# Optimization experiments

Hardware: AMD Instinct MI355X
Metric: run time of the kernel (lower is better)

Reference implementation:

```python
import math
import jax, jax.numpy as jnp
from jax import lax

D_MODEL = 1024
BATCH = 4
SEQ = 8192
DEPTH = 1

MIX_WIDTH = D_MODEL
SSD_WIDTH = MIX_WIDTH // 2
SSD_HEAD_DIM = 64
SSD_HEADS = SSD_WIDTH // SSD_HEAD_DIM
SSD_GROUPS = 2
SSD_HEADS_PER_GROUP = SSD_HEADS // SSD_GROUPS
D_STATE = 128
CONV_K = 5
CHUNK = 128
ATTN_WIDTH = MIX_WIDTH - SSD_WIDTH
HEAD_DIM = 64
ATTN_HEADS = ATTN_WIDTH // HEAD_DIM
ATTN_KV_HEADS = 2
Q_PER_KV = ATTN_HEADS // ATTN_KV_HEADS
WINDOW = 128
BLOCK = 128
ROPE_DIMS = HEAD_DIM // 4
ROPE_THETA = 500000.0
D_FF = 2816
N_MOD = 9
EPS = 1e-6
DT_MIN = 0.001
DT_MAX = 0.1
A_MIN = 1.0
A_MAX = 16.0

CONV_DIM = SSD_WIDTH + 2 * SSD_GROUPS * D_STATE
N_DT = 2 * SSD_HEADS
KV_WIDTH = ATTN_KV_HEADS * HEAD_DIM
S_Z = SSD_WIDTH
S_XBC = S_Z + CONV_DIM
S_DT = S_XBC + N_DT
S_Q = S_DT + ATTN_WIDTH
S_K = S_Q + KV_WIDTH
IN_WIDTH = S_K + KV_WIDTH


def _rms(t):
    tf = t.astype(jnp.float32)
    return tf * lax.rsqrt(jnp.mean(tf * tf, axis=-1, keepdims=True) + EPS)


def _ada_norm(h, gain, shift, scale):
    return _rms(h) * gain * (1.0 + scale) + shift


def _swiglu(u, wg, wu, wd):
    return (jax.nn.silu(u @ wg) * (u @ wu)) @ wd


def _ssd_chunked(xs, dt, a, bm, cm, strict):
    b_, s_, g, r, p = xs.shape
    n = bm.shape[-1]
    nc = s_ // CHUNK
    da = (dt * a).reshape(b_, nc, CHUNK, g, r)
    xdt = (xs * dt[..., None]).reshape(b_, nc, CHUNK, g, r, p)
    bc = bm.reshape(b_, nc, CHUNK, g, n)
    cc = cm.reshape(b_, nc, CHUNK, g, n)
    cs = jnp.cumsum(jnp.moveaxis(da, (1, 2), (3, 4)), axis=-1)
    seg = cs[..., :, None] - cs[..., None, :]
    mask = jnp.tril(jnp.ones((CHUNK, CHUNK), dtype=bool), k=-1 if strict else 0)
    lmat = jnp.exp(jnp.where(mask, seg, -jnp.inf))
    cb = jnp.einsum('bclgn,bcsgn->bgcls', cc, bc)
    y_diag = jnp.einsum('bgcls,bgrcls,bcsgrp->bclgrp', cb, lmat, xdt)
    decay_states = jnp.exp(cs[..., -1:] - cs)
    states = jnp.einsum('bclgn,bgrcl,bclgrp->bcgrpn', bc, decay_states, xdt)
    chunk_decay = jnp.exp(cs[..., -1])

    def step(hstate, inp):
        st, dec = inp
        return hstate * dec[..., None, None] + st, hstate

    h0 = jnp.zeros((b_, g, r, p, n), jnp.float32)
    _, h_in = lax.scan(step, h0, (jnp.moveaxis(states, 1, 0), jnp.moveaxis(chunk_decay, -1, 0)))
    h_in = jnp.moveaxis(h_in, 0, 1)
    y_off = jnp.einsum('bclgn,bcgrpn,bgrcl->bclgrp', cc, h_in, jnp.exp(cs))
    return (y_diag + y_off).reshape(b_, s_, g, r, p)


def _partial_rope(t, positions):
    half = ROPE_DIMS // 2
    inv = ROPE_THETA ** (-jnp.arange(half, dtype=jnp.float32) * 2.0 / ROPE_DIMS)
    ang = positions.astype(jnp.float32)[:, :, None, None] * inv
    cos, sin = jnp.cos(ang), jnp.sin(ang)
    t1, t2, rest = t[..., :half], t[..., half:ROPE_DIMS], t[..., ROPE_DIMS:]
    return jnp.concatenate([t1 * cos - t2 * sin, t2 * cos + t1 * sin, rest], axis=-1)


def _window_attention(q, k, v, sink_logit):
    b_, s_ = q.shape[:2]
    nb = s_ // BLOCK
    qb = q.reshape(b_, nb, BLOCK, ATTN_KV_HEADS, Q_PER_KV, HEAD_DIM)

    def band(t):
        tp = jnp.pad(t, ((0, 0), (BLOCK, BLOCK), (0, 0), (0, 0)))
        tp = tp.reshape(b_, nb + 2, BLOCK, ATTN_KV_HEADS, HEAD_DIM)
        return jnp.concatenate([tp[:, :-2], tp[:, 1:-1], tp[:, 2:]], axis=2)

    kb, vb = band(k), band(v)
    scores = jnp.einsum('bnqkgd,bnjkd->bnkgqj', qb, kb) * (HEAD_DIM ** -0.5)
    qi = jnp.arange(nb)[:, None] * BLOCK + jnp.arange(BLOCK)[None, :]
    kj = jnp.arange(nb)[:, None] * BLOCK - BLOCK + jnp.arange(3 * BLOCK)[None, :]
    valid = (jnp.abs(qi[:, :, None] - kj[:, None, :]) <= WINDOW) & ((kj >= 0) & (kj < s_))[:, None, :]
    scores = jnp.where(valid[None, :, None, None], scores.astype(jnp.float32), -jnp.inf)
    sink = sink_logit.astype(jnp.float32).reshape(ATTN_KV_HEADS, Q_PER_KV)[:, :, None, None]
    m = jnp.maximum(jnp.max(scores, axis=-1, keepdims=True), sink)
    pr = jnp.exp(scores - m)
    denom = jnp.sum(pr, axis=-1, keepdims=True) + jnp.exp(sink - m)
    out = jnp.einsum('bnkgqj,bnjkd->bnqkgd', pr / denom, vb)
    return out.reshape(b_, s_, ATTN_WIDTH)


def _token_mix(u, positions, w_in, conv_w, conv_b, dt_bias, a_log, d_skip, ssd_norm_w,
               q_norm_w, k_norm_w, sink_logit, w_out):
    b_, s_, _ = u.shape
    proj = u @ w_in
    z, xbc, dt_raw, q, k, v = jnp.split(proj, [S_Z, S_XBC, S_DT, S_Q, S_K], axis=-1)
    pad = CONV_K // 2
    xbc = lax.conv_general_dilated(xbc, conv_w.astype(xbc.dtype)[:, None, :], (1,), [(pad, pad)],
                                   dimension_numbers=('NWC', 'WIO', 'NWC'),
                                   feature_group_count=CONV_DIM) + conv_b
    xbc = jax.nn.silu(xbc)
    xs, bm, cm = jnp.split(xbc, [SSD_WIDTH, SSD_WIDTH + SSD_GROUPS * D_STATE], axis=-1)
    xs = xs.reshape(b_, s_, SSD_GROUPS, SSD_HEADS_PER_GROUP, SSD_HEAD_DIM)
    bm = bm.reshape(b_, s_, SSD_GROUPS, D_STATE)
    cm = cm.reshape(b_, s_, SSD_GROUPS, D_STATE)
    dt = jax.nn.softplus(dt_raw.reshape(b_, s_, 2, SSD_GROUPS, SSD_HEADS_PER_GROUP)
                         + dt_bias.reshape(2, SSD_GROUPS, SSD_HEADS_PER_GROUP))
    a = -jnp.exp(a_log.astype(jnp.float32)).reshape(2, SSD_GROUPS, SSD_HEADS_PER_GROUP)
    y_fwd = _ssd_chunked(xs, dt[:, :, 0], a[0], bm, cm, strict=False)
    flip = lambda t: jnp.flip(t, axis=1)
    y_bwd = flip(_ssd_chunked(flip(xs), flip(dt[:, :, 1]), a[1], flip(bm), flip(cm), strict=True))
    y = y_fwd + y_bwd + xs * d_skip.reshape(SSD_GROUPS, SSD_HEADS_PER_GROUP)[:, :, None]
    y = y.reshape(b_, s_, SSD_WIDTH) * jax.nn.silu(z)
    y_ssd = _rms(y) * ssd_norm_w
    q = q.reshape(b_, s_, ATTN_HEADS, HEAD_DIM)
    k = k.reshape(b_, s_, ATTN_KV_HEADS, HEAD_DIM)
    v = v.reshape(b_, s_, ATTN_KV_HEADS, HEAD_DIM)
    q = _partial_rope(_rms(q) * q_norm_w, positions)
    k = _partial_rope(_rms(k) * k_norm_w, positions)
    q = q.reshape(b_, s_, ATTN_KV_HEADS, Q_PER_KV, HEAD_DIM)
    y_attn = _window_attention(q, k, v, sink_logit)
    return jnp.concatenate([y_ssd, y_attn], axis=-1) @ w_out


def setup_inputs(seed: int = 0) -> dict:
    key = jax.random.key(seed)
    ks = jax.random.split(key, 24)
    f32 = jnp.float32
    L = DEPTH

    def nrm(k, shape, s):
        return jax.random.normal(k, shape, f32) * s

    x = nrm(ks[0], (BATCH, SEQ, D_MODEL), 1.0)
    c = nrm(ks[1], (BATCH, D_MODEL), 1.0)
    positions = jnp.tile(jnp.arange(SEQ, dtype=jnp.int32)[None, :], (BATCH, 1))
    w_ada = nrm(ks[2], (L, D_MODEL, N_MOD * D_MODEL), 0.5 * D_MODEL ** -0.5)
    b_ada = nrm(ks[3], (L, N_MOD * D_MODEL), 0.01)
    norm_ffn1 = 1.0 + nrm(ks[4], (L, D_MODEL), 0.01)
    ffn1_wg = nrm(ks[5], (L, D_MODEL, D_FF), D_MODEL ** -0.5)
    ffn1_wu = nrm(ks[6], (L, D_MODEL, D_FF), D_MODEL ** -0.5)
    ffn1_wd = nrm(ks[7], (L, D_FF, D_MODEL), D_FF ** -0.5)
    norm_mix = 1.0 + nrm(ks[8], (L, D_MODEL), 0.01)
    w_in = nrm(ks[9], (L, D_MODEL, IN_WIDTH), D_MODEL ** -0.5)
    conv_w = nrm(ks[10], (L, CONV_K, CONV_DIM), CONV_K ** -0.5)
    conv_b = nrm(ks[11], (L, CONV_DIM), 0.01)
    dt0 = jnp.exp(jax.random.uniform(ks[12], (L, 2, SSD_HEADS), f32, math.log(DT_MIN), math.log(DT_MAX)))
    dt_bias = dt0 + jnp.log(-jnp.expm1(-dt0))
    a_log = jnp.log(jax.random.uniform(ks[13], (L, 2, SSD_HEADS), f32, A_MIN, A_MAX))
    d_skip = 1.0 + nrm(ks[14], (L, SSD_HEADS), 0.01)
    ssd_norm_w = 1.0 + nrm(ks[15], (L, SSD_WIDTH), 0.01)
    q_norm_w = 1.0 + nrm(ks[16], (L, HEAD_DIM), 0.01)
    k_norm_w = 1.0 + nrm(ks[17], (L, HEAD_DIM), 0.01)
    sink_logit = nrm(ks[18], (L, ATTN_HEADS), 0.5)
    w_out = nrm(ks[19], (L, MIX_WIDTH, D_MODEL), MIX_WIDTH ** -0.5)
    norm_ffn2 = 1.0 + nrm(ks[20], (L, D_MODEL), 0.01)
    ffn2_wg = nrm(ks[21], (L, D_MODEL, D_FF), D_MODEL ** -0.5)
    ffn2_wu = nrm(ks[22], (L, D_MODEL, D_FF), D_MODEL ** -0.5)
    ffn2_wd = nrm(ks[23], (L, D_FF, D_MODEL), D_FF ** -0.5)
    return {"x": x, "c": c, "positions": positions, "w_ada": w_ada, "b_ada": b_ada,
            "norm_ffn1": norm_ffn1, "ffn1_wg": ffn1_wg, "ffn1_wu": ffn1_wu, "ffn1_wd": ffn1_wd,
            "norm_mix": norm_mix, "w_in": w_in, "conv_w": conv_w, "conv_b": conv_b,
            "dt_bias": dt_bias, "a_log": a_log, "d_skip": d_skip, "ssd_norm_w": ssd_norm_w,
            "q_norm_w": q_norm_w, "k_norm_w": k_norm_w, "sink_logit": sink_logit, "w_out": w_out,
            "norm_ffn2": norm_ffn2, "ffn2_wg": ffn2_wg, "ffn2_wu": ffn2_wu, "ffn2_wd": ffn2_wd}


def reference(x, c, positions, w_ada, b_ada, norm_ffn1, ffn1_wg, ffn1_wu, ffn1_wd, norm_mix,
              w_in, conv_w, conv_b, dt_bias, a_log, d_skip, ssd_norm_w, q_norm_w, k_norm_w,
              sink_logit, w_out, norm_ffn2, ffn2_wg, ffn2_wu, ffn2_wd):
    h = x.astype(jnp.float32)
    cs = jax.nn.silu(c.astype(jnp.float32))
    b_ = c.shape[0]
    for l in range(DEPTH):
        mod = (cs @ w_ada[l] + b_ada[l]).reshape(b_, N_MOD, 1, D_MODEL)
        sh1, sc1, g1, sh2, sc2, g2, sh3, sc3, g3 = [mod[:, i] for i in range(N_MOD)]
        h = h + 0.5 * (1.0 + g1) * _swiglu(_ada_norm(h, norm_ffn1[l], sh1, sc1),
                                           ffn1_wg[l], ffn1_wu[l], ffn1_wd[l])
        u = _ada_norm(h, norm_mix[l], sh2, sc2)
        h = h + (1.0 + g2) * _token_mix(u, positions, w_in[l], conv_w[l], conv_b[l], dt_bias[l],
                                        a_log[l], d_skip[l], ssd_norm_w[l], q_norm_w[l],
                                        k_norm_w[l], sink_logit[l], w_out[l])
        h = h + 0.5 * (1.0 + g3) * _swiglu(_ada_norm(h, norm_ffn2[l], sh3, sc3),
                                           ffn2_wg[l], ffn2_wu[l], ffn2_wd[l])
    return h.astype(x.dtype)
```

## Files before the change

### kernel.hip

```cpp
#include <hip/hip_runtime.h>
#include <hip/hip_cooperative_groups.h>
#include <cstdio>
#include <cstdint>
namespace cg = cooperative_groups;
namespace pg8 {
#define PG8_LAS __attribute__((address_space(3)))
typedef unsigned short bf16_t;
typedef short bf16x8 __attribute__((ext_vector_type(8)));
typedef float f32x4 __attribute__((ext_vector_type(4)));
typedef unsigned u32x4 __attribute__((ext_vector_type(4)));
constexpr int BM = 256, BK = 64, HALF = 128, HTB = HALF * BK * 2  , STAGE_BYTES = 8 * HTB, NXCD = 8, WGM = 2;

__host__ __device__ __forceinline__ int lds_byte(int r, int c) { const int st = (r >> 4) * 2 + (c >> 5), rr = r & 15, cc = c & 31, ob = rr * 64 + cc * 2; return st * 1024 + (ob ^ (((ob >> 9) & 1) << 5)); }
__host__ __device__ __forceinline__ void stage_rc(int b, int& R, int& C) { const int st = b / 1024, sb = b % 1024, swz = sb ^ (((sb >> 9) & 1) << 5); R = (st >> 1) * 16 + swz / 64; C = (st & 1) * 32 + (swz % 64) / 2; }
__host__ __device__ __forceinline__ int perm32(int rho) { const int n = rho >> 4, i = rho & 15; return 8 * (i >> 2) + 4 * n + (i & 3); }

struct Unit { int pm, pn; };
struct Gemm { const bf16_t* A; const bf16_t* Bt; int M, N, K; size_t bstep; int pmb; };

struct StaticOrder {
    int nM, nN, nwg, G, c, wgm;
    __host__ __device__ void init(int M, int N, int G_, int c_, int wgm_ = WGM) { nM = M / BM; nN = N / BM; nwg = nM * nN; G = G_; c = c_; wgm = wgm_; }
    __host__ __device__ bool next(int i, Unit& u) const {
        const long L = (long)i * G + c; if (L >= nwg) return false;
// ... 344 lines not shown
        if (r < I_D)  { transpose_item<0>(A.wd2, DFF, D, A.WD2, scr, r, F.lane); continue; } r -= I_D;
        transpose_item<0>(A.wout, D, D, A.WOUT, scr, r, F.lane);
    }
    constexpr int NCG = NMOD / 64, NKS = D / 64;
    for (int it = gw; it < NCG * NKS; it += NGW) {
        const int cgp = it % NCG, ks = it / NCG, n = cgp * 64 + F.lane, k0 = ks * 64;
        float s[4], acc[4] = {0.f, 0.f, 0.f, 0.f};
#pragma unroll
        for (int b = 0; b < 4; ++b) s[b] = silu_f(A.c[b * D + k0 + F.lane]);
        const float* wp = A.wada + (size_t)k0 * NMOD + n;
#pragma unroll 32
        for (int kk = 0; kk < 64; ++kk) { const float w = wp[(size_t)kk * NMOD];
#pragma unroll
            for (int b = 0; b < 4; ++b) acc[b] += w * __uint_as_float(__builtin_amdgcn_readlane(__float_as_uint(s[b]), kk)); }
        const float bias = ks == 0 ? A.bada[n] : 0.f;
#pragma unroll
        for (int b = 0; b < 4; ++b) __hip_atomic_fetch_add(A.mod + b * NMOD + n, acc[b] + bias, __ATOMIC_RELAXED, __HIP_MEMORY_SCOPE_AGENT);
    }
}

template <int MAP>
__device__ __forceinline__ void scale_item(const float* W, int K, int N, bf16* WB, size_t copy_stride, const float* gain, const float* mod, int i_shift, int i_scale, float* sW, int sw_stride, LAS float* scr, int item, int lane) {
    const int nblk = (N + 31) / 32, kb = item / nblk, nb = item % nblk, k0 = 64 * kb, n0 = 32 * nb;
    const int nn = n0 + (lane & 31);
#pragma unroll
    for (int i = 0; i < 32; ++i) { const int kk = 2 * i + (lane >> 5); scr[kk * 33 + (lane & 31)] = nn < N ? W[(size_t)(k0 + kk) * N + nn] : 0.f; }
    float gsv[4], shv[4];
    { const float gn = gain[k0 + lane];
#pragma unroll
      for (int b = 0; b < 4; ++b) { gsv[b] = gn * (1.0f + mod[b * NMOD + i_scale * D + k0 + lane]); shv[b] = mod[b * NMOD + i_shift * D + k0 + lane]; } }
    LDS_WAIT(); asm volatile("" ::: "memory");
    { float acc[4] = {0.f, 0.f, 0.f, 0.f};
#pragma unroll 16
      for (int kk = 0; kk < 64; ++kk) { const float w = scr[kk * 33 + (lane & 31)];
#pragma unroll
          for (int b = 0; b < 4; ++b) acc[b] += w * __uint_as_float(__builtin_amdgcn_readlane(__float_as_uint(shv[b]), kk)); }
      if (lane < 32 && nn < N) {
#pragma unroll
          for (int b = 0; b < 4; ++b) __hip_atomic_fetch_add(sW + b * sw_stride + map_row<MAP>(nn), acc[b], __ATOMIC_RELAXED, __HIP_MEMORY_SCOPE_AGENT); } }
    const int c = lane & 7;
#pragma unroll
    for (int b = 0; b < 4; ++b) {
        float gk[8];
#pragma unroll
        for (int jj = 0; jj < 8; ++jj) gk[jj] = __shfl(gsv[b], 8 * c + jj);
#pragma unroll
        for (int j = 0; j < 4; ++j) { const int n = (lane >> 3) + 8 * j; const LAS float* s = scr + (8 * c) * 33 + n;
            v4u o; o.x = pk2(s[0 * 33] * gk[0], s[1 * 33] * gk[1]); o.y = pk2(s[2 * 33] * gk[2], s[3 * 33] * gk[3]); o.z = pk2(s[4 * 33] * gk[4], s[5 * 33] * gk[5]); o.w = pk2(s[6 * 33] * gk[6], s[7 * 33] * gk[7]);
            if (n0 + n < N) *(v4u*)(WB + b * copy_stride + (size_t)map_row<MAP>(n0 + n) * K + k0 + 8 * c) = o; }
    }
    LDS_WAIT(); asm volatile("" ::: "memory");
}
struct PrepArgs { const float *win, *wg2, *wu2, *gain2, *gain3, *mod; bf16 *WINB, *WGU2B; float *sW2, *sW3; };
__device__ __forceinline__ void prep_phase(const Frame& F, const PrepArgs& A) {
    LAS float* scr = (LAS float*)(F.lds + F.wave * 16384);
    const int gw = F.vcu * NWAVES + F.wave, NGW = F.G * NWAVES;
    constexpr int I_GU = (D / 64) * (DFF / 32), I_IN = (D / 64) * ((IN_WIDTH + 31) / 32);
    for (int it = gw; it < 2 * I_GU + I_IN; it += NGW) {
        int r = it;
        if (r < I_IN) { scale_item<3>(A.win, D, IN_WIDTH, A.WINB, (size_t)NPROJ_PAD * D, A.gain2, A.mod, 3, 4, A.sW2, NPROJ_PAD, scr, r, F.lane); continue; } r -= I_IN;
        if (r < I_GU) { scale_item<1>(A.wg2, D, DFF, A.WGU2B, (size_t)NGU * D, A.gain3, A.mod, 6, 7, A.sW3, NGU, scr, r, F.lane); continue; } r -= I_GU;
        scale_item<2>(A.wu2, D, DFF, A.WGU2B, (size_t)NGU * D, A.gain3, A.mod, 6, 7, A.sW3, NGU, scr, r, F.lane);
    }
    { const int gt = (F.vcu * NTHR + F.tid), NT = F.G * NTHR; v4u z = {0u, 0u, 0u, 0u}; constexpr int PER = (NPROJ_PAD - IN_WIDTH) * D / 8;
      for (int i = gt; i < 4 * PER; i += NT) { const int b = i / PER, j = i % PER; *(v4u*)(A.WINB + (size_t)b * NPROJ_PAD * D + (size_t)IN_WIDTH * D + (size_t)j * 8) = z; } }
}

template <bool IN_BF16>
__device__ __forceinline__ void norm_phase(const Frame& F, const void* xin_, const float* gain, const float* mod, int i_shift, int i_scale, bf16* U) {
    const int gw = F.vcu * NWAVES + F.wave, NGW = F.G * NWAVES;
    for (int m0 = gw * 16; m0 < M; m0 += NGW * 16) {
        const int b = m0 / SEQ;
        f32x4 gs[4], sh[4];
#pragma unroll
        for (int j = 0; j < 4; ++j) { const int col = 4 * F.lane + 256 * j;
            const f32x4 g = *(const f32x4*)(gain + col), sc = *(const f32x4*)(mod + b * NMOD + i_scale * D + col);
            gs[j] = g * (sc + 1.0f); sh[j] = *(const f32x4*)(mod + b * NMOD + i_shift * D + col); }
        for (int r4 = 0; r4 < 16; r4 += 4) {
            f32x4 v[4][4]; float s[4];
#pragma unroll
            for (int q = 0; q < 4; ++q) {
                if (IN_BF16) { const v2u* xr = (const v2u*)((const bf16*)xin_ + (size_t)(m0 + r4 + q) * D) + F.lane;
#pragma unroll
                    for (int j = 0; j < 4; ++j) { const v2u w = xr[64 * j]; v[q][j] = (f32x4){bf_lo(w.x), bf_hi(w.x), bf_lo(w.y), bf_hi(w.y)}; } }
                else { const f32x4* xr = (const f32x4*)((const float*)xin_ + (size_t)(m0 + r4 + q) * D) + F.lane;
#pragma unroll
                    for (int j = 0; j < 4; ++j) v[q][j] = xr[64 * j]; } }
#pragma unroll
            for (int q = 0; q < 4; ++q) { s[q] = 0.f;
#pragma unroll
                for (int j = 0; j < 4; ++j) s[q] += (v[q][j].x * v[q][j].x + v[q][j].y * v[q][j].y) + (v[q][j].z * v[q][j].z + v[q][j].w * v[q][j].w); }
#pragma unroll
            for (int o = 1; o < 64; o <<= 1) {
#pragma unroll
                for (int q = 0; q < 4; ++q) s[q] += __shfl_xor(s[q], o); }
#pragma unroll
            for (int q = 0; q < 4; ++q) {
                const float rstd = rsqrtf(s[q] * (1.f / D) + EPS);
                v2u* o8 = (v2u*)(U + (size_t)(m0 + r4 + q) * D) + F.lane;
#pragma unroll
                for (int j = 0; j < 4; ++j) { const f32x4 o = v[q][j] * rstd * gs[j] + sh[j]; v2u w; w.x = pk2(o.x, o.y); w.y = pk2(o.z, o.w); o8[64 * j] = w; }
            }
        }
    }
}
typedef GAS unsigned gu32;
#define RLX_AGENT __ATOMIC_RELAXED, __HIP_MEMORY_SCOPE_AGENT
#define XB_TMO      128
#define XB_XCNT(j)  (256  + 64 * (j))
#define XB_XSUB(j)  (1280 + 64 * (j))
#define XB_XGEN(j)  (2304 + 64 * (j))
#define XB_TOP      3328
#define XB_TOPGEN   3392
#define XCD_BAR_WORDS 3456
#define XB_SPIN_CAP (1u << 18)

__device__ __forceinline__ unsigned xb_ld(unsigned* p)              { return __hip_atomic_load(p, __ATOMIC_RELAXED, __HIP_MEMORY_SCOPE_AGENT); }
__device__ __forceinline__ unsigned xb_add(unsigned* p, unsigned v) { return __hip_atomic_fetch_add(p, v, __ATOMIC_RELAXED, __HIP_MEMORY_SCOPE_AGENT); }
__device__ __forceinline__ unsigned xb_xcc_id() { return (unsigned)__builtin_amdgcn_s_getreg((3 << 11) | 20) & 0xFu; }
#define XB_SPIN(cond, bar) do { unsigned _sp = 0; while (cond) { __builtin_amdgcn_s_sleep(1); \
    if ((++_sp & 255u) == 0u) { if (xb_ld(&(bar)[XB_TMO])) break; if (_sp > XB_SPIN_CAP) { atomicAdd(&(bar)[XB_TMO], 1u); break; } } } } while (0)

struct XcdBarrier {
    unsigned* bar; unsigned x;
    volatile LAS unsigned* st;
};

__device__ __forceinline__ XcdBarrier xcd_barrier_post(unsigned* bar, volatile LAS unsigned* st) {
    XcdBarrier b; b.bar = bar; b.x = xb_xcc_id(); b.st = st;
    if (threadIdx.x == 0) (void)xb_add(&bar[XB_XCNT(b.x)], 1u);
    return b;
}
__device__ __forceinline__ void xcd_barrier_complete(unsigned* bar, unsigned x, unsigned& nloc, unsigned& nx) {
    const unsigned G = gridDim.x * gridDim.y * gridDim.z;
    unsigned sum, cnt, mine, sp = 0u;
    for (;;) {
        sum = 0u; cnt = 0u; mine = 0u;
#pragma unroll
        for (unsigned j = 0; j < 16; ++j) { const unsigned c = xb_ld(&bar[XB_XCNT(j)]); sum += c; cnt += (c > 0u) ? 1u : 0u; mine = (j == x) ? c : mine; }
        if (sum == G) break;
        __builtin_amdgcn_s_sleep(1);
        if ((++sp & 255u) == 0u) { if (xb_ld(&bar[XB_TMO])) break; if (sp > XB_SPIN_CAP) { atomicAdd(&bar[XB_TMO], 1u); break; } }
    }
    nloc = mine > 0u ? mine : 1u; nx = cnt > 0u ? cnt : 1u;
}

__device__ __forceinline__ void xcd_barrier(const XcdBarrier& b) {
    asm volatile("s_waitcnt vmcnt(0)" ::: "memory");
    __syncthreads();
    if (threadIdx.x == 0) {
        unsigned* bar = b.bar;
        __builtin_amdgcn_s_waitcnt(0);
        unsigned nloc = b.st[0], nx = b.st[1];
        if (nloc == 0u) { xcd_barrier_complete(bar, b.x, nloc, nx); b.st[0] = nloc; b.st[1] = nx; }
        const unsigned old = xb_add(&bar[XB_XSUB(b.x)], 1u);
        const unsigned gen = old / nloc;
        if (old + 1u == (gen + 1u) * nloc) {
            __builtin_amdgcn_fence(__ATOMIC_RELEASE, "agent");
            asm volatile("s_waitcnt vmcnt(0)" ::: "memory");
            const unsigned og = xb_add(&bar[XB_TOP], 1u);
            const unsigned tg = og / nx;
            if (og + 1u == (tg + 1u) * nx) xb_add(&bar[XB_TOPGEN], 1u);
            else XB_SPIN(xb_ld(&bar[XB_TOPGEN]) == tg, bar);
            __builtin_amdgcn_fence(__ATOMIC_ACQUIRE, "agent");
            xb_add(&bar[XB_XGEN(b.x)], 1u);
            asm volatile("s_waitcnt vmcnt(0)" ::: "memory");
        } else {
            XB_SPIN(xb_ld(&bar[XB_XGEN(b.x)]) == gen, bar);
            __builtin_amdgcn_fence(__ATOMIC_ACQUIRE, "agent");
            asm volatile("s_waitcnt vmcnt(0)" ::: "memory");
        }
    }
    __syncthreads();
}
struct ConvArgs { bf16* P; bf16* XBC; const float *conv_w, *conv_b, *qnw, *knw; const int* pos; };
__device__ __forceinline__ void cvt8(const v4u r, float (&f)[8]) { f[0] = bf_lo(r.x); f[1] = bf_hi(r.x); f[2] = bf_lo(r.y); f[3] = bf_hi(r.y); f[4] = bf_lo(r.z); f[5] = bf_hi(r.z); f[6] = bf_lo(r.w); f[7] = bf_hi(r.w); }
__device__ __forceinline__ void conv_phase(const Frame& F, const ConvArgs& A) {
    for (int item = F.vcu; item < BATCH * NCHUNK; item += F.G) {
        const int b = item / NCHUNK, c = item % NCHUNK;
        const size_t rowb = (size_t)b * SEQ;
        {
            const int cg8 = F.tid & 127, ch = cg8 * 8;
            float w[5][8], bias[8];
#pragma unroll
            for (int k = 0; k < 5; ++k) { const f32x4 a = *(const f32x4*)(A.conv_w + k * 1024 + ch), d = *(const f32x4*)(A.conv_w + k * 1024 + ch + 4);
                w[k][0] = a.x; w[k][1] = a.y; w[k][2] = a.z; w[k][3] = a.w; w[k][4] = d.x; w[k][5] = d.y; w[k][6] = d.z; w[k][7] = d.w; }
            { const f32x4 a = *(const f32x4*)(A.conv_b + ch), d = *(const f32x4*)(A.conv_b + ch + 4); bias[0] = a.x; bias[1] = a.y; bias[2] = a.z; bias[3] = a.w; bias[4] = d.x; bias[5] = d.y; bias[6] = d.z; bias[7] = d.w; }
#pragma unroll 1
            for (int it = 0; it < 4; ++it) {
                const int t0 = c * CH + ((F.tid >> 7) + 4 * it) * 8;
                v4u rows[12];
#pragma unroll
                for (int j = 0; j < 12; ++j) { const int t = t0 - 2 + j; rows[j] = (v4u){0u, 0u, 0u, 0u}; if (t >= 0 && t < SEQ) rows[j] = *(const v4u*)(A.P + (rowb + t) * NPROJ + PXBC + ch); }
#pragma unroll
                for (int i = 0; i < 8; ++i) {
                    float f0[8], f1[8], f2[8], f3[8], f4[8], o[8];
                    cvt8(rows[i], f0); cvt8(rows[i + 1], f1); cvt8(rows[i + 2], f2); cvt8(rows[i + 3], f3); cvt8(rows[i + 4], f4);
#pragma unroll
                    for (int j = 0; j < 8; ++j) { const float v = bias[j] + w[0][j] * f0[j] + w[1][j] * f1[j] + w[2][j] * f2[j] + w[3][j] * f3[j] + w[4][j] * f4[j]; o[j] = silu_f(v); }
                    v4u ov; ov.x = pk2(o[0], o[1]); ov.y = pk2(o[2], o[3]); ov.z = pk2(o[4], o[5]); ov.w = pk2(o[6], o[7]);
                    *(v4u*)(A.XBC + (rowb + t0 + i) * 1024 + ch) = ov;
                }
            }
        }
#pragma unroll 1
        for (int it4 = 0; it4 < 2; ++it4) {
            v4u raw[10];
#pragma unroll
            for (int u = 0; u < 10; ++u) { const int sidx = F.tid + NTHR * (10 * it4 + u), tok = sidx / 80, slot = sidx % 80; raw[u] = *(const v4u*)(A.P + (rowb + c * CH + tok) * NPROJ + PQ + slot * 8); }
#pragma unroll
            for (int u = 0; u < 10; ++u) {
                const int sidx = F.tid + NTHR * (10 * it4 + u), tok = sidx / 80, slot = sidx % 80, head = slot >> 3, part = slot & 7;
                const int t = c * CH + tok;
                bf16* p = A.P + (rowb + t) * NPROJ + PQ + slot * 8;
                float v[8]; cvt8(raw[u], v);
                float ss = 0.f;
#pragma unroll
                for (int j = 0; j < 8; ++j) ss += v[j] * v[j];
                ss += __shfl_xor(ss, 1); ss += __shfl_xor(ss, 2); ss += __shfl_xor(ss, 4);
                const float rstd = rsqrtf(ss * (1.f / 64.f) + EPS);
                const float* nw = (head < 8 ? A.qnw : A.knw) + part * 8;
                const f32x4 w0 = *(const f32x4*)nw, w1 = *(const f32x4*)(nw + 4);
                v[0] *= rstd * w0.x; v[1] *= rstd * w0.y; v[2] *= rstd * w0.z; v[3] *= rstd * w0.w; v[4] *= rstd * w1.x; v[5] *= rstd * w1.y; v[6] *= rstd * w1.z; v[7] *= rstd * w1.w;
                float oth[8];
#pragma unroll
                for (int j = 0; j < 8; ++j) oth[j] = __shfl_xor(v[j], 1);
                if (part < 2) {
                    const float posf = (float)A.pos[rowb + t];
                    const float sgn = part == 0 ? -1.f : 1.f;
                    const float inv[8] = {1.0f, 0.19392274f, 0.03760603f, 0.0072926646f, 0.0014142136f, 0.00027424819f, 5.3182957e-05f, 1.0313385e-05f};
#pragma unroll
                    for (int j = 0; j < 8; ++j) {
                        const float ang = posf * inv[j];
                        const float nrev = rintf(ang * 0.15915494309189535f);
                        float rr = fmaf(-nrev, 6.2831855f, ang); rr = fmaf(-nrev, -1.7484555e-7f, rr);
                        const float sn = __sinf(rr), cs = __cosf(rr);
                        v[j] = v[j] * cs + sgn * oth[j] * sn;
                    }
                }
                const float sc = head < 8 ? QSCALE : 1.0f;
                v4u ov; ov.x = pk2(v[0] * sc, v[1] * sc); ov.y = pk2(v[2] * sc, v[3] * sc); ov.z = pk2(v[4] * sc, v[5] * sc); ov.w = pk2(v[6] * sc, v[7] * sc);
                *(v4u*)p = ov;
            }
        }
    }
}
template <int NCOL>
__device__ __forceinline__ void stage_load(const Frame& F, v4u* tmp, const bf16* src, size_t row0, int src_pitch, int col0) {
    constexpr int CPR = NCOL / 8, PER = 128 * CPR / NTHR;
#pragma unroll
    for (int j = 0; j < PER; ++j) { const int i = F.tid + NTHR * j, r = i / CPR, cc = i % CPR; tmp[j] = *(const v4u*)(src + (row0 + r) * src_pitch + col0 + cc * 8); }
}
template <int NCOL>
__device__ __forceinline__ void stage_store(const Frame& F, const v4u* tmp, LAS unsigned char* dst, int dst_pitch) {
    constexpr int CPR = NCOL / 8, PER = 128 * CPR / NTHR;
#pragma unroll
    for (int j = 0; j < PER; ++j) { const int i = F.tid + NTHR * j, r = i / CPR, cc = i % CPR; *(LAS v4u*)(dst + r * dst_pitch + cc * 16) = tmp[j]; }
}
__device__ __forceinline__ void scan128(float& lo, float& hi, float& total, int lane) {
#pragma unroll
    for (int o = 1; o < 64; o <<= 1) { const float a = __shfl_up(lo, o), b2 = __shfl_up(hi, o); if (lane >= o) { lo += a; hi += b2; } }
    const float tl = __shfl(lo, 63); hi += tl; total = __shfl(hi, 63);
}
struct SsdArgs { const bf16* P; const bf16* XBC; const float* DT; const float *a_log, *d_skip, *ssd_nw; bf16* ST; float* CD; bf16* Y; float* ssq; };

// ... 18 lines not shown
            float w0, w1;
            if (dir == 0) { w0 = __expf(tot - p0) * dt0; w1 = __expf(tot - p1) * dt1; }
            else          { w0 = __expf(p0 - da0) * dt0; w1 = __expf(p1 - da1) * dt1; }
            wts[F.wave * 128 + lane] = w0; wts[F.wave * 128 + 64 + lane] = w1;
            if (lane == 0) A.CD[(bc * 2 + dir) * 8 + h] = __expf(tot);
        }
        __syncthreads();
        f32x16 acc[4][2];
#pragma unroll
        for (int nt = 0; nt < 4; ++nt)
#pragma unroll
            for (int pt = 0; pt < 2; ++pt)
#pragma unroll
                for (int r = 0; r < 16; ++r) acc[nt][pt][r] = 0.f;
#pragma unroll 2
        for (int ks = 0; ks < 8; ++ks) {
            const int s0 = 16 * ks + 8 * h5;
            const f32x4 wa = *(const LAS f32x4*)(wts + F.wave * 128 + s0), wb = *(const LAS f32x4*)(wts + F.wave * 128 + s0 + 4);
            const float wv[8] = {wa.x, wa.y, wa.z, wa.w, wb.x, wb.y, wb.z, wb.w};
            bf16x8 xb[2];
#pragma unroll
            for (int pt = 0; pt < 2; ++pt) {
                const bf16x8 raw = frag_tr(Xs, XS_PITCH, s0, s0 + 4, hh * 64 + 32 * pt, lane);
                v4u pk;
                pk.x = pk2(__uint_as_float(((unsigned)(unsigned short)raw[0]) << 16) * wv[0], __uint_as_float(((unsigned)(unsigned short)raw[1]) << 16) * wv[1]);
                pk.y = pk2(__uint_as_float(((unsigned)(unsigned short)raw[2]) << 16) * wv[2], __uint_as_float(((unsigned)(unsigned short)raw[3]) << 16) * wv[3]);
                pk.z = pk2(__uint_as_float(((unsigned)(unsigned short)raw[4]) << 16) * wv[4], __uint_as_float(((unsigned)(unsigned short)raw[5]) << 16) * wv[5]);
                pk.w = pk2(__uint_as_float(((unsigned)(unsigned short)raw[6]) << 16) * wv[6], __uint_as_float(((unsigned)(unsigned short)raw[7]) << 16) * wv[7]);
                xb[pt] = __builtin_bit_cast(bf16x8, pk);
            }
#pragma unroll
            for (int nt = 0; nt < 4; ++nt) {
                const bf16x8 bt = frag_tr_perm(Bs, BS_PITCH, s0, s0 + 4, 64 * (nt >> 1), nt & 1, lane);
#pragma unroll
                for (int pt = 0; pt < 2; ++pt) acc[nt][pt] = mfma32(bt, xb[pt], acc[nt][pt]);
            }
        }
        bf16* st = A.ST + ((size_t)((bc * 2 + dir) * 8 + h)) * 8192;
#pragma unroll
        for (int nt = 0; nt < 4; ++nt)
#pragma unroll
            for (int pt = 0; pt < 2; ++pt) { bf16* dst = st + (32 * pt + (lane & 31)) * 128 + 64 * (nt >> 1) + 32 * h5 + 16 * (nt & 1);
                v4u w0, w1; w0.x = pk2(acc[nt][pt][0], acc[nt][pt][1]); w0.y = pk2(acc[nt][pt][2], acc[nt][pt][3]); w0.z = pk2(acc[nt][pt][4], acc[nt][pt][5]); w0.w = pk2(acc[nt][pt][6], acc[nt][pt][7]);
                w1.x = pk2(acc[nt][pt][8], acc[nt][pt][9]); w1.y = pk2(acc[nt][pt][10], acc[nt][pt][11]); w1.z = pk2(acc[nt][pt][12], acc[nt][pt][13]); w1.w = pk2(acc[nt][pt][14], acc[nt][pt][15]);
                *(v4u*)dst = w0; *(v4u*)(dst + 8) = w1; }
    }
}

__device__ __forceinline__ void ssd_scan_phase(const Frame& F, const SsdArgs& A) {
    const int gt = F.vcu * NTHR + F.tid, NT = F.G * NTHR;
    for (int e = gt; e < BATCH * 2 * 8 * 64 * 32; e += NT) {
        const int n4 = e & 31, p = (e >> 5) & 63, h = (e >> 11) & 7, dir = (e >> 14) & 1, b = e >> 15;
        float st[4] = {0.f, 0.f, 0.f, 0.f};
        for (int c8 = 0; c8 < NCHUNK; c8 += 32) {
            v2u v[32]; float cd[32];
#pragma unroll
            for (int j = 0; j < 32; ++j) { const int c = dir == 0 ? (c8 + j) : (NCHUNK - 1 - c8 - j); const int bc = b * NCHUNK + c;
                v[j] = *(const v2u*)(A.ST + ((size_t)((bc * 2 + dir) * 8 + h)) * 8192 + p * 128 + 4 * n4); cd[j] = A.CD[(bc * 2 + dir) * 8 + h]; }
#pragma unroll
            for (int j = 0; j < 32; ++j) { const int c = dir == 0 ? (c8 + j) : (NCHUNK - 1 - c8 - j); const int bc = b * NCHUNK + c;
                v2u o; o.x = pk2(st[0], st[1]); o.y = pk2(st[2], st[3]);
                *(v2u*)(A.ST + ((size_t)((bc * 2 + dir) * 8 + h)) * 8192 + p * 128 + 4 * n4) = o;
                st[0] = st[0] * cd[j] + bf_lo(v[j].x); st[1] = st[1] * cd[j] + bf_hi(v[j].x); st[2] = st[2] * cd[j] + bf_lo(v[j].y); st[3] = st[3] * cd[j] + bf_hi(v[j].y); }
        }
    }
}
struct AttnArgs { const bf16* P; bf16* Y; const float* sink; const float *qnw, *knw; const float* ssq; };
__device__ __forceinline__ void attn_phase(const Frame& F, const AttnArgs& A) {
    LAS unsigned char* Ks = F.lds; LAS unsigned char* Vs = F.lds + 384 * KV_PITCH;
    const int lane = F.lane, h5 = lane >> 5, r32 = lane & 31;
    float mref;
    { float a = fabsf(A.qnw[lane]), b2 = fabsf(A.knw[lane]);
#pragma unroll
      for (int o = 1; o < 64; o <<= 1) { a = fmaxf(a, __shfl_xor(a, o)); b2 = fmaxf(b2, __shfl_xor(b2, o)); }
      mref = fminf(8.0f * LOG2E * a * b2 * 1.01f + 0.5f, 100.f); }
    v4u kt[6], vt[6];
    auto kv_fetch = [&](int item) {
        const int kvh = item / (BATCH * NCHUNK), bq = item % (BATCH * NCHUNK), b = bq / NCHUNK, qb = bq % NCHUNK; const size_t rowb = (size_t)b * SEQ;
#pragma unroll
        for (int jj = 0; jj < 6; ++jj) { const int i = F.tid + NTHR * jj, r = i >> 3, cc = i & 7, j = qb * 128 - 128 + r;
            kt[jj] = (v4u){0u, 0u, 0u, 0u}; vt[jj] = (v4u){0u, 0u, 0u, 0u};
            if (j >= 0 && j < SEQ) { const bf16* src = A.P + (rowb + j) * NPROJ + kvh * 64 + cc * 8; kt[jj] = *(const v4u*)(src + PK); vt[jj] = *(const v4u*)(src + PV); } }
    };
    if (F.vcu < BATCH * NCHUNK * 2) kv_fetch(F.vcu);
    for (int item = F.vcu; item < BATCH * NCHUNK * 2; item += F.G) {
        const int kvh = item / (BATCH * NCHUNK), bq = item % (BATCH * NCHUNK), b = bq / NCHUNK, qb = bq % NCHUNK;
        const size_t rowb = (size_t)b * SEQ;
        __syncthreads();
#pragma unroll
        for (int jj = 0; jj < 6; ++jj) { const int i = F.tid + NTHR * jj, r = i >> 3, cc = i & 7;
            *(LAS v4u*)(Ks + r * KV_PITCH + cc * 16) = kt[jj]; *(LAS v4u*)(Vs + r * KV_PITCH + cc * 16) = vt[jj]; }
        __syncthreads();
        if (item + F.G < BATCH * NCHUNK * 2) kv_fetch(item + F.G);
        const int hq = kvh * 4 + (F.wave & 3), qhalf = F.wave >> 2;
        const float sinkl = A.sink[hq] * LOG2E;
#pragma unroll 1
        for (int qt = 0; qt < 2; ++qt) {
            const int o = 64 * qhalf + 32 * qt;
            const int ir = o + r32;
            bf16x8 qf[4];
            { const bf16* qp = A.P + (rowb + qb * 128 + ir) * NPROJ + PQ + hq * 64 + 8 * h5;
#pragma unroll
              for (int kd = 0; kd < 4; ++kd) qf[kd] = *(const bf16x8*)(qp + 16 * kd); }
            float lsum = h5 == 0 ? __builtin_amdgcn_exp2f(sinkl - mref) : 0.0f;
            f32x16 oacc[2];
#pragma unroll
            for (int r = 0; r < 16; ++r) { oacc[0][r] = 0.f; oacc[1][r] = 0.f; }
#pragma unroll 1
            for (int ks = 0; ks < 6; ++ks) {
                const int kstart = -128 + 64 * ks;
                if (kstart > o + 31 + 128 || kstart + 63 < o - 128) continue;
                f32x16 st[2];
#pragma unroll
// ... 137 lines not shown
                    for (int i = 0; i < 8; ++i) { y[i] = yacc[pt][r0 + i] * silu_f(zf[i]); sq += y[i] * y[i]; }
                    v4u w; w.x = pk2(y[0] * nw0.x, y[1] * nw0.y); w.y = pk2(y[2] * nw0.z, y[3] * nw0.w); w.z = pk2(y[4] * nw1.x, y[5] * nw1.y); w.w = pk2(y[6] * nw1.z, y[7] * nw1.w);
                    *(v4u*)(yp + 8 * q) = w;
                }
                sq += __shfl_xor(sq, 32);
                if (h5 == 0) __hip_atomic_fetch_add(A.ssq + row0 + l, sq, __ATOMIC_RELAXED, __HIP_MEMORY_SCOPE_AGENT);
            }
        }
    }
}
#ifndef MK_ONE_LAUNCH
#define MK_ONE_LAUNCH 1
#endif
constexpr int NPHASE = 11;
struct Args { const float* in[25]; float* out; unsigned char* ws; int ph_lo, ph_hi; };
__global__ void __launch_bounds__(NTHR, 2) hybrid_fwd(Args args) {
    extern __shared__ __attribute__((aligned(16))) unsigned char lds_raw[];
    Frame F;
    F.lds = (LAS unsigned char*)lds_raw;
    F.tid = threadIdx.x; F.lane = F.tid & 63; F.wave = __builtin_amdgcn_readfirstlane(F.tid >> 6);
    F.G = gridDim.x; { const int bx = blockIdx.x; F.vcu = (F.G % 8 == 0) ? (bx % 8) * (F.G / 8) + bx / 8 : bx; }
    unsigned char* ws = args.ws;
    const float* x = args.in[0]; const float* cvec = args.in[1]; const int* pos = (const int*)args.in[2];
    const float *w_ada = args.in[3], *b_ada = args.in[4], *norm_ffn1 = args.in[5], *ffn1_wg = args.in[6], *ffn1_wu = args.in[7], *ffn1_wd = args.in[8], *norm_mix = args.in[9], *w_in = args.in[10];
    const float *conv_w = args.in[11], *conv_b = args.in[12], *dt_bias = args.in[13], *a_log = args.in[14], *d_skip = args.in[15], *ssd_nw = args.in[16], *qnw = args.in[17], *knw = args.in[18], *sink = args.in[19];
    const float *w_out = args.in[20], *norm_ffn2 = args.in[21], *ffn2_wg = args.in[22], *ffn2_wu = args.in[23], *ffn2_wd = args.in[24];
    float* out = args.out;
    float* mod = (float*)(ws + WS_CTL + CTL_MOD);
    bf16 *WGU1 = (bf16*)(ws + WS_WGU1), *WD1 = (bf16*)(ws + WS_WD1), *WINB = (bf16*)(ws + WS_WINB), *WOUT = (bf16*)(ws + WS_WOUT), *WGU2B = (bf16*)(ws + WS_WGU2B), *WD2 = (bf16*)(ws + WS_WD2);
    float* DT = (float*)(ws + WS_DT); float* CD = (float*)(ws + WS_CD); float* ssq = (float*)(ws + WS_CTL + CTL_SSQ); float* rssq1 = (float*)(ws + WS_CTL + CTL_RSSQ1); float* rssq2 = (float*)(ws + WS_CTL + CTL_RSSQ2); float* sW2 = (float*)(ws + WS_CTL + CTL_SW2); float* sW3 = (float*)(ws + WS_CTL + CTL_SW3);
    bf16 *U = (bf16*)(ws + WS_U), *H = (bf16*)(ws + WS_H), *P = (bf16*)(ws + WS_H), *XBC = (bf16*)out, *ST = (bf16*)out + (size_t)M * 1024, *X1 = (bf16*)(ws + WS_X1);
    const int lo = args.ph_lo, hi = args.ph_hi;
    cg::grid_group grid = cg::this_grid();
    volatile LAS unsigned* xbst = (volatile LAS unsigned*)(F.lds + L_END);
    if (F.tid < 2) xbst[F.tid] = 0u;
    __syncthreads();
    XcdBarrier bar; bar.bar = (unsigned*)(ws + WS_CTL + CTL_BAR); bar.x = 0; bar.st = xbst;
    if (hi - lo > 1) bar = xcd_barrier_post((unsigned*)(ws + WS_CTL + CTL_BAR), xbst);
#ifndef PHM
#define PHM 0xffff
#endif
#ifndef WGM_N4
#define WGM_N4 2
#endif
#ifndef EPI_ALIGN
#define EPI_ALIGN true
#endif
#ifndef DUPM
#define DUPM 0
#endif
#define IN(k) (((PHM >> (k)) & 1) && lo <= (k) && (k) < hi)
#define SEAM(k) do { if (IN(k) && IN((k) + 1)) xcd_barrier(bar); } while (0)
#define DUP(k) (((DUPM >> (k)) & 1) != 0)
#define PHASE(k, ...) if (IN(k)) { __VA_ARGS__; if (DUP(k)) { xcd_barrier(bar); __VA_ARGS__; } } SEAM(k);
    if (lo > hi) grid.sync();
    PHASE(0, { P0Args A{ffn1_wg, ffn1_wu, ffn1_wd, w_out, ffn2_wd, cvec, w_ada, b_ada, WGU1, WD1, WOUT, WD2, mod}; p0_prologue(F, A); })
    PHASE(1, { norm_phase<false>(F, x, norm_ffn1, mod, 0, 1, U); PrepArgs A{w_in, ffn2_wg, ffn2_wu, norm_mix, norm_ffn2, mod, WINB, WGU2B, sW2, sW3}; prep_phase(F, A); })
    PHASE(2, { pg8::Gemm g{U, WGU1, M, NGU, D, 0, 1 << 30}; pg8::StaticOrder S; S.init(M, NGU, F.G, (int)blockIdx.x); pg8::EpiSwiGLU<false> E{H, nullptr, nullptr, DFF, 0, SEQ};
        pg8::gemm_phase<pg8::EpiSwiGLU<false>, pg8::StaticOrder, true, true>(F.lds, g, S, E); })
    PHASE(3, { pg8::Gemm g{H, WD1, M, D, DFF, 0, 1 << 30}; pg8::StaticOrder S; S.init(M, D, F.G, (int)blockIdx.x, WGM_N4); pg8::EpiResid<false, true, false, true> E{x, X1, mod + 2 * D, nullptr, rssq1, D, NMOD, SEQ, 0.5f, 0.f};
        pg8::gemm_phase<pg8::EpiResid<false, true, false, true>, pg8::StaticOrder, EPI_ALIGN, true>(F.lds, g, S, E); })
    PHASE(4, { pg8::Gemm g{X1, WINB, M, NPROJ_PAD, D, (size_t)NPROJ_PAD * D * 2, SEQ / 256}; pg8::StaticOrder S; S.init(M, NPROJ_PAD, F.G, (int)blockIdx.x); pg8::EpiProj E{P, DT, dt_bias, rssq1, sW2, NPROJ, NPROJ / 256, NPROJ_PAD, SEQ};
        pg8::gemm_phase<pg8::EpiProj, pg8::StaticOrder, true, true>(F.lds, g, S, E); })
    PHASE(5, { ConvArgs A{P, XBC, conv_w, conv_b, qnw, knw, pos}; conv_phase(F, A); if (F.G != BATCH * NCHUNK) xcd_barrier(bar); else __syncthreads();
               SsdArgs B{P, XBC, DT, a_log, d_skip, ssd_nw, ST, CD, U, ssq}; ssd_states_phase(F, B); })
    PHASE(6, { SsdArgs A{P, XBC, DT, a_log, d_skip, ssd_nw, ST, CD, U, ssq}; ssd_scan_phase(F, A); })
    PHASE(7, { SsdArgs A{P, XBC, DT, a_log, d_skip, ssd_nw, ST, CD, U, ssq}; ssd_out_phase(F, A); if (F.G != BATCH * NCHUNK) xcd_barrier(bar); else __syncthreads();
               AttnArgs B{P, U, sink, qnw, knw, ssq}; attn_phase(F, B); })
    PHASE(8, { pg8::Gemm g{U, WOUT, M, D, D, 0, 1 << 30}; pg8::StaticOrder S; S.init(M, D, F.G, (int)blockIdx.x, WGM_N4); pg8::EpiResid<true, true, true, true> E{X1, X1, mod + 5 * D, ssq, rssq2, D, NMOD, SEQ, 1.0f, 1.f / 512.f};
        pg8::gemm_phase<pg8::EpiResid<true, true, true, true>, pg8::StaticOrder, EPI_ALIGN, true>(F.lds, g, S, E); })
    PHASE(9, { pg8::Gemm g{X1, WGU2B, M, NGU, D, (size_t)NGU * D * 2, SEQ / 256}; pg8::StaticOrder S; S.init(M, NGU, F.G, (int)blockIdx.x); pg8::EpiSwiGLU<true> E{H, rssq2, sW3, DFF, NGU, SEQ};
        pg8::gemm_phase<pg8::EpiSwiGLU<true>, pg8::StaticOrder, true, true>(F.lds, g, S, E); })
    PHASE(10, { pg8::Gemm g{H, WD2, M, D, DFF, 0, 1 << 30}; pg8::StaticOrder S; S.init(M, D, F.G, (int)blockIdx.x, WGM_N4); pg8::EpiResid<true, false> E{X1, out, mod + 8 * D, nullptr, nullptr, D, NMOD, SEQ, 0.5f, 0.f};
        pg8::gemm_phase<pg8::EpiResid<true, false>, pg8::StaticOrder, EPI_ALIGN, true>(F.lds, g, S, E); })
#undef IN
#undef SEAM
}

extern "C" void kernel_launch(void* const* d_in, const int* in_sizes, int n_in, void* d_out, int out_size, void* d_ws, size_t ws_size, hipStream_t stream) {
    static int grid = 0;
    if (grid == 0) {
        if (n_in != 25 || in_sizes[0] != M * D || out_size != M * D || ws_size < WS_END) { fprintf(stderr, "kernel_launch: unexpected shapes (n_in %d, in0 %d, out %d, ws %zu)\n", n_in, n_in > 0 ? in_sizes[0] : -1, out_size, ws_size); grid = -1; return; }
        int dev = 0, cus = 0, per_cu = 0;
        if (hipGetDevice(&dev) != hipSuccess || hipDeviceGetAttribute(&cus, hipDeviceAttributeMultiprocessorCount, dev) != hipSuccess) { grid = -1; return; }
        if (hipFuncSetAttribute((const void*)hybrid_fwd, hipFuncAttributeMaxDynamicSharedMemorySize, LDS_BYTES) != hipSuccess) { fprintf(stderr, "kernel_launch: hipFuncSetAttribute failed\n"); grid = -1; return; }
        if (hipOccupancyMaxActiveBlocksPerMultiprocessor(&per_cu, (const void*)hybrid_fwd, NTHR, LDS_BYTES) != hipSuccess || per_cu < 1) { fprintf(stderr, "kernel_launch: occupancy query says %d\n", per_cu); per_cu = 1; }
        (void)hipGetLastError();
        grid = cus * per_cu;
        if (grid > 256) grid = 256;
    }
    if (grid < 0) return;
    if (hipMemsetAsync((char*)d_ws + WS_CTL, 0, CTL_ZERO_BYTES, stream) != hipSuccess) { fprintf(stderr, "kernel_launch: memset failed\n"); return; }
    Args a{};
    for (int i = 0; i < 25; ++i) a.in[i] = (const float*)d_in[i];
    a.out = (float*)d_out; a.ws = (unsigned char*)d_ws;
#if MK_ONE_LAUNCH
    a.ph_lo = 0; a.ph_hi = NPHASE;
    void* kargs[] = {&a};
    hipError_t e = hipLaunchCooperativeKernel((const void*)hybrid_fwd, dim3(grid), dim3(NTHR), kargs, LDS_BYTES, stream);
    if (e != hipSuccess) fprintf(stderr, "kernel_launch: cooperative launch failed: %s (grid %d)\n", hipGetErrorString(e), grid);
#else
    for (int p = 0; p < NPHASE; ++p) { a.ph_lo = p; a.ph_hi = p + 1; hipLaunchKernelGGL(hybrid_fwd, dim3(grid), dim3(NTHR), LDS_BYTES, stream, a); }
#endif
}
```

Baseline: 1.516 ms.

## Hide weight-prep work inside grid barrier waits and shrink register arrays

Adds a barrier variant in which thread 0 handles the cross-XCD barrier protocol while the other waves run weight scale/convert items. The prep work moves out of phase 1 and is spread across the seams after phases 1, 2 and 3, so it fills barrier idle time instead of adding to the critical path. It also processes norm rows one at a time and shrinks the unrolled load batches in the conv and scan phases, which lowers register pressure at the cost of less memory-level parallelism. The overlap only runs when the item count fits in 21 slots per block and all phases run in a single launch.

```diff
diff --git a/kernel.hip b/kernel.hip
--- a/kernel.hip
+++ b/kernel.hip
@@ -420,11 +420,20 @@
     LDS_WAIT(); asm volatile("" ::: "memory");
 }
 struct PrepArgs { const float *win, *wg2, *wu2, *gain2, *gain3, *mod; bf16 *WINB, *WGU2B; float *sW2, *sW3; };
-__device__ __forceinline__ void prep_phase(const Frame& F, const PrepArgs& A) {
+constexpr int PREP_I_GU = (D / 64) * (DFF / 32), PREP_I_IN = (D / 64) * ((IN_WIDTH + 31) / 32), PREP_ITEMS = 2 * PREP_I_GU + PREP_I_IN;
+__device__ __forceinline__ void prep_one(const Frame& F, const PrepArgs& A, int k) {
+    LAS float* scr = (LAS float*)(F.lds + F.wave * 16384);
+    int r = F.vcu + F.G * k;
+    if (r >= PREP_ITEMS) return;
+    if (r < PREP_I_IN) { scale_item<3>(A.win, D, IN_WIDTH, A.WINB, (size_t)NPROJ_PAD * D, A.gain2, A.mod, 3, 4, A.sW2, NPROJ_PAD, scr, r, F.lane); return; } r -= PREP_I_IN;
+    if (r < PREP_I_GU) { scale_item<1>(A.wg2, D, DFF, A.WGU2B, (size_t)NGU * D, A.gain3, A.mod, 6, 7, A.sW3, NGU, scr, r, F.lane); return; } r -= PREP_I_GU;
+    scale_item<2>(A.wu2, D, DFF, A.WGU2B, (size_t)NGU * D, A.gain3, A.mod, 6, 7, A.sW3, NGU, scr, r, F.lane);
+}
+__device__ __forceinline__ void prep_phase(const Frame& F, const PrepArgs& A, bool do_items) {
     LAS float* scr = (LAS float*)(F.lds + F.wave * 16384);
     const int gw = F.vcu * NWAVES + F.wave, NGW = F.G * NWAVES;
     constexpr int I_GU = (D / 64) * (DFF / 32), I_IN = (D / 64) * ((IN_WIDTH + 31) / 32);
-    for (int it = gw; it < 2 * I_GU + I_IN; it += NGW) {
+    for (int it = gw; do_items && it < 2 * I_GU + I_IN; it += NGW) {
         int r = it;
         if (r < I_IN) { scale_item<3>(A.win, D, IN_WIDTH, A.WINB, (size_t)NPROJ_PAD * D, A.gain2, A.mod, 3, 4, A.sW2, NPROJ_PAD, scr, r, F.lane); continue; } r -= I_IN;
         if (r < I_GU) { scale_item<1>(A.wg2, D, DFF, A.WGU2B, (size_t)NGU * D, A.gain3, A.mod, 6, 7, A.sW3, NGU, scr, r, F.lane); continue; } r -= I_GU;
@@ -444,31 +453,20 @@
         for (int j = 0; j < 4; ++j) { const int col = 4 * F.lane + 256 * j;
             const f32x4 g = *(const f32x4*)(gain + col), sc = *(const f32x4*)(mod + b * NMOD + i_scale * D + col);
             gs[j] = g * (sc + 1.0f); sh[j] = *(const f32x4*)(mod + b * NMOD + i_shift * D + col); }
-        for (int r4 = 0; r4 < 16; r4 += 4) {
-            f32x4 v[4][4]; float s[4];
-#pragma unroll
-            for (int q = 0; q < 4; ++q) {
-                if (IN_BF16) { const v2u* xr = (const v2u*)((const bf16*)xin_ + (size_t)(m0 + r4 + q) * D) + F.lane;
-#pragma unroll
-                    for (int j = 0; j < 4; ++j) { const v2u w = xr[64 * j]; v[q][j] = (f32x4){bf_lo(w.x), bf_hi(w.x), bf_lo(w.y), bf_hi(w.y)}; } }
-                else { const f32x4* xr = (const f32x4*)((const float*)xin_ + (size_t)(m0 + r4 + q) * D) + F.lane;
-#pragma unroll
-                    for (int j = 0; j < 4; ++j) v[q][j] = xr[64 * j]; } }
-#pragma unroll
-            for (int q = 0; q < 4; ++q) { s[q] = 0.f;
-#pragma unroll
-                for (int j = 0; j < 4; ++j) s[q] += (v[q][j].x * v[q][j].x + v[q][j].y * v[q][j].y) + (v[q][j].z * v[q][j].z + v[q][j].w * v[q][j].w); }
-#pragma unroll
-            for (int o = 1; o < 64; o <<= 1) {
-#pragma unroll
-                for (int q = 0; q < 4; ++q) s[q] += __shfl_xor(s[q], o); }
-#pragma unroll
-            for (int q = 0; q < 4; ++q) {
-                const float rstd = rsqrtf(s[q] * (1.f / D) + EPS);
-                v2u* o8 = (v2u*)(U + (size_t)(m0 + r4 + q) * D) + F.lane;
-#pragma unroll
-                for (int j = 0; j < 4; ++j) { const f32x4 o = v[q][j] * rstd * gs[j] + sh[j]; v2u w; w.x = pk2(o.x, o.y); w.y = pk2(o.z, o.w); o8[64 * j] = w; }
-            }
+        for (int r = 0; r < 16; ++r) {
+            f32x4 v[4]; float s = 0.f;
+            if (IN_BF16) { const v2u* xr = (const v2u*)((const bf16*)xin_ + (size_t)(m0 + r) * D) + F.lane;
+#pragma unroll
+                for (int j = 0; j < 4; ++j) { const v2u w = xr[64 * j]; v[j] = (f32x4){bf_lo(w.x), bf_hi(w.x), bf_lo(w.y), bf_hi(w.y)}; } }
+            else { const f32x4* xr = (const f32x4*)((const float*)xin_ + (size_t)(m0 + r) * D) + F.lane;
+#pragma unroll
+                for (int j = 0; j < 4; ++j) v[j] = xr[64 * j]; }
+#pragma unroll
+            for (int j = 0; j < 4; ++j) s += (v[j].x * v[j].x + v[j].y * v[j].y) + (v[j].z * v[j].z + v[j].w * v[j].w);
+            const float rstd = rsqrtf(wave_sum(s) * (1.f / D) + EPS);
+            v2u* o8 = (v2u*)(U + (size_t)(m0 + r) * D) + F.lane;
+#pragma unroll
+            for (int j = 0; j < 4; ++j) { const f32x4 o = v[j] * rstd * gs[j] + sh[j]; v2u w; w.x = pk2(o.x, o.y); w.y = pk2(o.z, o.w); o8[64 * j] = w; }
         }
     }
 }
@@ -541,6 +539,36 @@
     }
     __syncthreads();
 }
+
+template <class WorkT>
+__device__ __forceinline__ void xcd_barrier_w(const XcdBarrier& b, const WorkT& work) {
+    asm volatile("s_waitcnt vmcnt(0)" ::: "memory");
+    __syncthreads();
+    if (threadIdx.x == 0) {
+        unsigned* bar = b.bar;
+        __builtin_amdgcn_s_waitcnt(0);
+        unsigned nloc = b.st[0], nx = b.st[1];
+        if (nloc == 0u) { xcd_barrier_complete(bar, b.x, nloc, nx); b.st[0] = nloc; b.st[1] = nx; }
+        const unsigned old = xb_add(&bar[XB_XSUB(b.x)], 1u);
+        const unsigned gen = old / nloc;
+        if (old + 1u == (gen + 1u) * nloc) {
+            __builtin_amdgcn_fence(__ATOMIC_RELEASE, "agent");
+            asm volatile("s_waitcnt vmcnt(0)" ::: "memory");
+            const unsigned og = xb_add(&bar[XB_TOP], 1u);
+            const unsigned tg = og / nx;
+            if (og + 1u == (tg + 1u) * nx) xb_add(&bar[XB_TOPGEN], 1u);
+            else XB_SPIN(xb_ld(&bar[XB_TOPGEN]) == tg, bar);
+            __builtin_amdgcn_fence(__ATOMIC_ACQUIRE, "agent");
+            xb_add(&bar[XB_XGEN(b.x)], 1u);
+            asm volatile("s_waitcnt vmcnt(0)" ::: "memory");
+        } else {
+            XB_SPIN(xb_ld(&bar[XB_XGEN(b.x)]) == gen, bar);
+            __builtin_amdgcn_fence(__ATOMIC_ACQUIRE, "agent");
+            asm volatile("s_waitcnt vmcnt(0)" ::: "memory");
+        }
+    } else if (threadIdx.x >= 64) work();
+    __syncthreads();
+}
 struct ConvArgs { bf16* P; bf16* XBC; const float *conv_w, *conv_b, *qnw, *knw; const int* pos; };
 __device__ __forceinline__ void cvt8(const v4u r, float (&f)[8]) { f[0] = bf_lo(r.x); f[1] = bf_hi(r.x); f[2] = bf_lo(r.y); f[3] = bf_hi(r.y); f[4] = bf_lo(r.z); f[5] = bf_hi(r.z); f[6] = bf_lo(r.w); f[7] = bf_hi(r.w); }
 __device__ __forceinline__ void conv_phase(const Frame& F, const ConvArgs& A) {
@@ -572,13 +600,13 @@
             }
         }
 #pragma unroll 1
-        for (int it4 = 0; it4 < 2; ++it4) {
-            v4u raw[10];
-#pragma unroll
-            for (int u = 0; u < 10; ++u) { const int sidx = F.tid + NTHR * (10 * it4 + u), tok = sidx / 80, slot = sidx % 80; raw[u] = *(const v4u*)(A.P + (rowb + c * CH + tok) * NPROJ + PQ + slot * 8); }
-#pragma unroll
-            for (int u = 0; u < 10; ++u) {
-                const int sidx = F.tid + NTHR * (10 * it4 + u), tok = sidx / 80, slot = sidx % 80, head = slot >> 3, part = slot & 7;
+        for (int it4 = 0; it4 < 5; ++it4) {
+            v4u raw[4];
+#pragma unroll
+            for (int u = 0; u < 4; ++u) { const int sidx = F.tid + NTHR * (4 * it4 + u), tok = sidx / 80, slot = sidx % 80; raw[u] = *(const v4u*)(A.P + (rowb + c * CH + tok) * NPROJ + PQ + slot * 8); }
+#pragma unroll
+            for (int u = 0; u < 4; ++u) {
+                const int sidx = F.tid + NTHR * (4 * it4 + u), tok = sidx / 80, slot = sidx % 80, head = slot >> 3, part = slot & 7;
                 const int t = c * CH + tok;
                 bf16* p = A.P + (rowb + t) * NPROJ + PQ + slot * 8;
                 float v[8]; cvt8(raw[u], v);
@@ -703,13 +731,13 @@
     for (int e = gt; e < BATCH * 2 * 8 * 64 * 32; e += NT) {
         const int n4 = e & 31, p = (e >> 5) & 63, h = (e >> 11) & 7, dir = (e >> 14) & 1, b = e >> 15;
         float st[4] = {0.f, 0.f, 0.f, 0.f};
-        for (int c8 = 0; c8 < NCHUNK; c8 += 32) {
-            v2u v[32]; float cd[32];
-#pragma unroll
-            for (int j = 0; j < 32; ++j) { const int c = dir == 0 ? (c8 + j) : (NCHUNK - 1 - c8 - j); const int bc = b * NCHUNK + c;
+        for (int c8 = 0; c8 < NCHUNK; c8 += 16) {
+            v2u v[16]; float cd[16];
+#pragma unroll
+            for (int j = 0; j < 16; ++j) { const int c = dir == 0 ? (c8 + j) : (NCHUNK - 1 - c8 - j); const int bc = b * NCHUNK + c;
                 v[j] = *(const v2u*)(A.ST + ((size_t)((bc * 2 + dir) * 8 + h)) * 8192 + p * 128 + 4 * n4); cd[j] = A.CD[(bc * 2 + dir) * 8 + h]; }
 #pragma unroll
-            for (int j = 0; j < 32; ++j) { const int c = dir == 0 ? (c8 + j) : (NCHUNK - 1 - c8 - j); const int bc = b * NCHUNK + c;
+            for (int j = 0; j < 16; ++j) { const int c = dir == 0 ? (c8 + j) : (NCHUNK - 1 - c8 - j); const int bc = b * NCHUNK + c;
                 v2u o; o.x = pk2(st[0], st[1]); o.y = pk2(st[2], st[3]);
                 *(v2u*)(A.ST + ((size_t)((bc * 2 + dir) * 8 + h)) * 8192 + p * 128 + 4 * n4) = o;
                 st[0] = st[0] * cd[j] + bf_lo(v[j].x); st[1] = st[1] * cd[j] + bf_hi(v[j].x); st[2] = st[2] * cd[j] + bf_lo(v[j].y); st[3] = st[3] * cd[j] + bf_hi(v[j].y); }
@@ -953,13 +981,17 @@
 #define IN(k) (((PHM >> (k)) & 1) && lo <= (k) && (k) < hi)
 #define SEAM(k) do { if (IN(k) && IN((k) + 1)) xcd_barrier(bar); } while (0)
 #define DUP(k) (((DUPM >> (k)) & 1) != 0)
+#define SEAMW(k, k0) do { if (IN(k) && IN((k) + 1)) { if (prep_in_bar) { const int kk0 = (k0); xcd_barrier_w(bar, [&]() { prep_one(F, PA, kk0 + F.wave - 1); }); } else xcd_barrier(bar); } } while (0)
+#define PHASEW(k, k0, ...) if (IN(k)) { __VA_ARGS__; } SEAMW(k, k0);
 #define PHASE(k, ...) if (IN(k)) { __VA_ARGS__; if (DUP(k)) { xcd_barrier(bar); __VA_ARGS__; } } SEAM(k);
     if (lo > hi) grid.sync();
     PHASE(0, { P0Args A{ffn1_wg, ffn1_wu, ffn1_wd, w_out, ffn2_wd, cvec, w_ada, b_ada, WGU1, WD1, WOUT, WD2, mod}; p0_prologue(F, A); })
-    PHASE(1, { norm_phase<false>(F, x, norm_ffn1, mod, 0, 1, U); PrepArgs A{w_in, ffn2_wg, ffn2_wu, norm_mix, norm_ffn2, mod, WINB, WGU2B, sW2, sW3}; prep_phase(F, A); })
-    PHASE(2, { pg8::Gemm g{U, WGU1, M, NGU, D, 0, 1 << 30}; pg8::StaticOrder S; S.init(M, NGU, F.G, (int)blockIdx.x); pg8::EpiSwiGLU<false> E{H, nullptr, nullptr, DFF, 0, SEQ};
+    const PrepArgs PA{w_in, ffn2_wg, ffn2_wu, norm_mix, norm_ffn2, mod, WINB, WGU2B, sW2, sW3};
+    const bool prep_in_bar = (PREP_ITEMS + F.G - 1) / F.G <= 21 && lo == 0 && hi == NPHASE;
+    PHASEW(1, 0, { norm_phase<false>(F, x, norm_ffn1, mod, 0, 1, U); prep_phase(F, PA, !prep_in_bar); })
+    PHASEW(2, 7, { pg8::Gemm g{U, WGU1, M, NGU, D, 0, 1 << 30}; pg8::StaticOrder S; S.init(M, NGU, F.G, (int)blockIdx.x); pg8::EpiSwiGLU<false> E{H, nullptr, nullptr, DFF, 0, SEQ};
         pg8::gemm_phase<pg8::EpiSwiGLU<false>, pg8::StaticOrder, true, true>(F.lds, g, S, E); })
-    PHASE(3, { pg8::Gemm g{H, WD1, M, D, DFF, 0, 1 << 30}; pg8::StaticOrder S; S.init(M, D, F.G, (int)blockIdx.x, WGM_N4); pg8::EpiResid<false, true, false, true> E{x, X1, mod + 2 * D, nullptr, rssq1, D, NMOD, SEQ, 0.5f, 0.f};
+    PHASEW(3, 14, { pg8::Gemm g{H, WD1, M, D, DFF, 0, 1 << 30}; pg8::StaticOrder S; S.init(M, D, F.G, (int)blockIdx.x, WGM_N4); pg8::EpiResid<false, true, false, true> E{x, X1, mod + 2 * D, nullptr, rssq1, D, NMOD, SEQ, 0.5f, 0.f};
         pg8::gemm_phase<pg8::EpiResid<false, true, false, true>, pg8::StaticOrder, EPI_ALIGN, true>(F.lds, g, S, E); })
     PHASE(4, { pg8::Gemm g{X1, WINB, M, NPROJ_PAD, D, (size_t)NPROJ_PAD * D * 2, SEQ / 256}; pg8::StaticOrder S; S.init(M, NPROJ_PAD, F.G, (int)blockIdx.x); pg8::EpiProj E{P, DT, dt_bias, rssq1, sW2, NPROJ, NPROJ / 256, NPROJ_PAD, SEQ};
         pg8::gemm_phase<pg8::EpiProj, pg8::StaticOrder, true, true>(F.lds, g, S, E); })
```

Result: no change. 1.510 ms (-0.4%).
